# Performance work log

Hardware: AMD Instinct MI355X
Metric: run time of the kernel (lower is better)

## Reference

```python
import jax, jax.numpy as jnp
from jax import lax
import numpy as np

D_MODEL = 1024
BATCH = 8
SEQ = 4096
DEPTH = 1

MEM_LEN = 256
D_MIX = D_MODEL
DSA_HEADS = 8
DSA_HEAD_DIM = 64
IDX_HEADS = 8
IDX_DIM = 32
TOPK_MAX = 256
Q_BLOCK = 128
GLA_HEADS = 4
GLA_DK = 64
GLA_DV = 128
GLA_GATE_RANK = 16
GLA_GATE_TEMP = 16.0
GLA_CHUNK = 64
ROPE_THETA = 500000.0
ROPE_FRACTION = 4
XATTN_HEADS = 4
XATTN_HEAD_DIM = D_MODEL // XATTN_HEADS
PEER_N_KEYS = 128
PEER_N_EXPERTS = PEER_N_KEYS * PEER_N_KEYS
PEER_HEADS = 8
PEER_D_KEY = 256
PEER_TOPK = 16
PEER_BLOCK = 128
LN_EPS = 1e-5
RMS_EPS = 1e-6
DEEPNORM_ALPHA = (2.0 * DEPTH) ** 0.25
DEEPNORM_BETA = (8.0 * DEPTH) ** -0.25
IN_SPLITS = (
    DSA_HEADS * DSA_HEAD_DIM,
    DSA_HEADS * DSA_HEAD_DIM,
    DSA_HEADS * DSA_HEAD_DIM,
    IDX_HEADS * IDX_DIM,
    IDX_DIM,
    IDX_HEADS,
    GLA_HEADS * GLA_DK,
    GLA_HEADS * GLA_DK,
    GLA_HEADS * GLA_DV,
    GLA_GATE_RANK,
    GLA_HEADS * GLA_DV,
)
IN_IS_VALUE = (False, False, True, False, False, False, False, False, True, False, False)
IN_WIDTH = sum(IN_SPLITS)


def layer_norm(x, g, b):
    xf = x.astype(jnp.float32)
    mu = jnp.mean(xf, axis=-1, keepdims=True)
    var = jnp.mean(jnp.square(xf - mu), axis=-1, keepdims=True)
    return ((xf - mu) * lax.rsqrt(var + LN_EPS) * g.astype(jnp.float32) + b.astype(jnp.float32)).astype(x.dtype)


def rms_norm(x, g):
    xf = x.astype(jnp.float32)
    return xf * lax.rsqrt(jnp.mean(jnp.square(xf), axis=-1, keepdims=True) + RMS_EPS) * g.astype(jnp.float32)


def rotary_partial(x, positions):
    d = x.shape[-1]
    r = d // ROPE_FRACTION
    half = r // 2
    inv_freq = ROPE_THETA ** (-jnp.arange(half, dtype=jnp.float32) / half)
    ang = positions.astype(jnp.float32)[..., None] * inv_freq
    cos = jnp.cos(ang)[:, :, None, :]
    sin = jnp.sin(ang)[:, :, None, :]
    xf = x.astype(jnp.float32)
    x1, x2, x_pass = xf[..., :half], xf[..., half:r], xf[..., r:]
    out = jnp.concatenate([x1 * cos - x2 * sin, x2 * cos + x1 * sin, x_pass], axis=-1)
    return out.astype(x.dtype)


def dsa_attention(q, k, v, q_idx, k_idx, w_idx):
    B, S = q.shape[0], q.shape[1]
    n_sel = min(TOPK_MAX, S // 4)
    nb = S // Q_BLOCK

    def to_blocks(a):
        return jnp.moveaxis(a.reshape((B, nb, Q_BLOCK) + a.shape[2:]), 1, 0)

    k_idx_f = k_idx.astype(jnp.float32)
    key_pos = jnp.arange(S)
    b_ix = jnp.arange(B)[:, None, None]
    idx_scale = IDX_DIM ** -0.5
    w_scale = IDX_HEADS ** -0.5
    attn_scale = DSA_HEAD_DIM ** -0.5

    def block(args):
        blk, qb, qib, wb = args
        q_pos = blk * Q_BLOCK + jnp.arange(Q_BLOCK)
        causal = key_pos[None, :] <= q_pos[:, None]
        dots = jnp.einsum('bqhd,bsd->bqhs', qib.astype(jnp.float32), k_idx_f) * idx_scale
        score = jnp.einsum('bqh,bqhs->bqs', wb.astype(jnp.float32) * w_scale, jax.nn.relu(dots))
        score = jnp.where(causal[None], score, -jnp.inf)
        _, sel = lax.top_k(score, n_sel)
        valid = sel <= q_pos[None, :, None]
        k_sel = k[b_ix, sel]
        v_sel = v[b_ix, sel]
        logits = jnp.einsum('bqhd,bqkhd->bqhk', qb.astype(jnp.float32), k_sel.astype(jnp.float32)) * attn_scale
        logits = jnp.where(valid[:, :, None, :], logits, -jnp.inf)
        p = jax.nn.softmax(logits, axis=-1)
        return jnp.einsum('bqhk,bqkhd->bqhd', p.astype(v.dtype), v_sel)

    outs = lax.map(block, (jnp.arange(nb), to_blocks(q), to_blocks(q_idx), to_blocks(w_idx)))
    return jnp.moveaxis(outs, 0, 1).reshape(B, S, DSA_HEADS * DSA_HEAD_DIM)


def gla_chunked(q, k, v, log_a):
    B, S, H, dk = q.shape
    dv = v.shape[-1]
    C = GLA_CHUNK
    N = S // C

    def chunks(a):
        return a.astype(jnp.float32).reshape(B, N, C, H, a.shape[-1]).transpose(0, 3, 1, 2, 4)

    qc = chunks(q) * dk ** -0.5
    kc, vc, ac = chunks(k), chunks(v), chunks(log_a)
    bcum = jnp.cumsum(ac, axis=3)
    b_last = bcum[:, :, :, -1:, :]
    q_dec = qc * jnp.exp(bcum)
    k_inv = kc * jnp.exp(-bcum)
    k_to_end = kc * jnp.exp(b_last - bcum)
    causal = jnp.tril(jnp.ones((C, C), dtype=bool))
    attn = jnp.where(causal, jnp.einsum('bhncd,bhnsd->bhncs', q_dec, k_inv), 0.0)
    o_intra = jnp.einsum('bhncs,bhnse->bhnce', attn, vc)
    chunk_kv = jnp.einsum('bhnsd,bhnse->bhnde', k_to_end, vc)
    chunk_decay = jnp.exp(b_last[:, :, :, 0, :])

    def step(state, inp):
        decay, kv = inp
        return decay[..., None] * state + kv, state

    init = jnp.zeros((B, H, dk, dv), jnp.float32)
    _, prev = lax.scan(step, init, (jnp.moveaxis(chunk_decay, 2, 0), jnp.moveaxis(chunk_kv, 2, 0)))
    prev = jnp.moveaxis(prev, 0, 2)
    o_inter = jnp.einsum('bhncd,bhnde->bhnce', q_dec, prev)
    return (o_intra + o_inter).transpose(0, 2, 3, 1, 4).reshape(B, S, H, dv)


def hybrid_mixer(x, positions, w_in, gate_up, gate_bias, norm_g, w_out):
    B, S, _ = x.shape
    proj = jnp.einsum('bsd,de->bse', x, w_in)
    splits = np.cumsum(IN_SPLITS)[:-1].tolist()
    (q, k, v, q_idx, k_idx, w_idx, g_q, g_k, g_v, g_lr, g_r) = jnp.split(proj, splits, axis=-1)

    def heads(a, n):
        return a.reshape(B, S, n, a.shape[-1] // n)

    q = rotary_partial(heads(q, DSA_HEADS), positions)
    k = rotary_partial(heads(k, DSA_HEADS), positions)
    q_idx = rotary_partial(heads(q_idx, IDX_HEADS), positions)
    k_idx = rotary_partial(k_idx[:, :, None, :], positions)[:, :, 0, :]
    y_dsa = dsa_attention(q, k, heads(v, DSA_HEADS), q_idx, k_idx, w_idx)

    log_a = jax.nn.log_sigmoid((g_lr @ gate_up + gate_bias).astype(jnp.float32)) / GLA_GATE_TEMP
    o = gla_chunked(heads(g_q, GLA_HEADS), heads(g_k, GLA_HEADS), heads(g_v, GLA_HEADS),
                    log_a.reshape(B, S, GLA_HEADS, GLA_DK))
    o = rms_norm(o, norm_g).reshape(B, S, GLA_HEADS * GLA_DV).astype(x.dtype)
    y_gla = o * jax.nn.silu(g_r)

    y = jnp.concatenate([y_dsa, y_gla], axis=-1)
    return y @ w_out


def memory_cross_attention(x, mem, w_q, w_k, w_v, w_o):
    B, S, _ = x.shape
    M = mem.shape[1]
    q = (x @ w_q).reshape(B, S, XATTN_HEADS, XATTN_HEAD_DIM)
    k = (mem @ w_k).reshape(B, M, XATTN_HEADS, XATTN_HEAD_DIM)
    v = (mem @ w_v).reshape(B, M, XATTN_HEADS, XATTN_HEAD_DIM)
    logits = jnp.einsum('bshd,bmhd->bhsm', q.astype(jnp.float32), k.astype(jnp.float32)) * XATTN_HEAD_DIM ** -0.5
    p = jax.nn.softmax(logits, axis=-1).astype(v.dtype)
    o = jnp.einsum('bhsm,bmhd->bshd', p, v).reshape(B, S, D_MODEL)
    return o @ w_o


def peer(x, w_query, sub_keys_1, sub_keys_2, expert_down, expert_up):
    B, S, D = x.shape
    half = PEER_D_KEY // 2
    q = (x @ w_query).reshape(B, S, PEER_HEADS, PEER_D_KEY).astype(jnp.float32)
    s1 = jnp.einsum('bshd,nd->bshn', q[..., :half], sub_keys_1.astype(jnp.float32))
    s2 = jnp.einsum('bshd,nd->bshn', q[..., half:], sub_keys_2.astype(jnp.float32))
    v1, i1 = lax.top_k(s1, PEER_TOPK)
    v2, i2 = lax.top_k(s2, PEER_TOPK)
    n_cand = PEER_TOPK * PEER_TOPK
    cand = (v1[..., :, None] + v2[..., None, :]).reshape(B, S, PEER_HEADS, n_cand)
    cand_idx = (i1[..., :, None] * PEER_N_KEYS + i2[..., None, :]).reshape(B, S, PEER_HEADS, n_cand)
    top_s, pos = lax.top_k(cand, PEER_TOPK)
    experts = jnp.take_along_axis(cand_idx, pos, axis=-1)
    gates = jax.nn.softmax(top_s, axis=-1)

    T = B * S
    nb = T // PEER_BLOCK
    hk = PEER_HEADS * PEER_TOPK
    xb = x.reshape(nb, PEER_BLOCK, D)
    eb = experts.reshape(nb, PEER_BLOCK, hk)
    gb = gates.reshape(nb, PEER_BLOCK, hk)

    def block(args):
        xt, et, gt = args
        u = expert_down[et]
        act = jax.nn.gelu(jnp.einsum('td,tkd->tk', xt, u).astype(jnp.float32), approximate=False)
        vv = expert_up[et]
        return jnp.einsum('tk,tkd->td', (gt * act).astype(xt.dtype), vv)

    y = lax.map(block, (xb, eb, gb))
    return y.reshape(B, S, D)


def setup_inputs(seed: int = 0) -> dict:
    key = jax.random.key(seed)
    ks = jax.random.split(key, 24)
    f32 = jnp.float32
    nrm = lambda k, shape, scale: jax.random.normal(k, shape, f32) * scale
    col_scale = jnp.concatenate([jnp.full((n,), DEEPNORM_BETA if is_v else 1.0, f32)
                                 for n, is_v in zip(IN_SPLITS, IN_IS_VALUE)])
    return {
        "x": nrm(ks[0], (BATCH, SEQ, D_MODEL), 1.0),
        "positions": jnp.broadcast_to(jnp.arange(SEQ, dtype=jnp.int32)[None, :], (BATCH, SEQ)),
        "mem": nrm(ks[1], (BATCH, MEM_LEN, D_MODEL), 1.0),
        "w_in": nrm(ks[2], (DEPTH, D_MODEL, IN_WIDTH), D_MODEL ** -0.5) * col_scale,
        "gla_gate_up": nrm(ks[3], (DEPTH, GLA_GATE_RANK, GLA_HEADS * GLA_DK), GLA_GATE_RANK ** -0.5),
        "gla_gate_bias": nrm(ks[4], (DEPTH, GLA_HEADS * GLA_DK), 0.1),
        "gla_norm_g": 1.0 + nrm(ks[5], (DEPTH, GLA_DV), 0.01),
        "w_out": nrm(ks[6], (DEPTH, D_MIX, D_MODEL), D_MIX ** -0.5) * DEEPNORM_BETA,
        "ln_mix_g": 1.0 + nrm(ks[7], (DEPTH, D_MODEL), 0.01),
        "ln_mix_b": nrm(ks[8], (DEPTH, D_MODEL), 0.01),
        "xattn_w_q": nrm(ks[9], (DEPTH, D_MODEL, D_MODEL), D_MODEL ** -0.5),
        "xattn_w_k": nrm(ks[10], (DEPTH, D_MODEL, D_MODEL), D_MODEL ** -0.5),
        "xattn_w_v": nrm(ks[11], (DEPTH, D_MODEL, D_MODEL), D_MODEL ** -0.5) * DEEPNORM_BETA,
        "xattn_w_o": nrm(ks[12], (DEPTH, D_MODEL, D_MODEL), D_MODEL ** -0.5) * DEEPNORM_BETA,
        "ln_mem_g": 1.0 + nrm(ks[13], (DEPTH, D_MODEL), 0.01),
        "ln_mem_b": nrm(ks[14], (DEPTH, D_MODEL), 0.01),
        "peer_w_query": nrm(ks[15], (DEPTH, D_MODEL, PEER_HEADS * PEER_D_KEY), D_MODEL ** -0.5),
        "peer_sub_keys_1": nrm(ks[16], (DEPTH, PEER_N_KEYS, PEER_D_KEY // 2), (PEER_D_KEY // 2) ** -0.5),
        "peer_sub_keys_2": nrm(ks[17], (DEPTH, PEER_N_KEYS, PEER_D_KEY // 2), (PEER_D_KEY // 2) ** -0.5),
        "peer_expert_down": nrm(ks[18], (DEPTH, PEER_N_EXPERTS, D_MODEL), D_MODEL ** -0.5),
        "peer_expert_up": nrm(ks[19], (DEPTH, PEER_N_EXPERTS, D_MODEL), PEER_HEADS ** -0.5) * DEEPNORM_BETA,
        "ln_ffn_g": 1.0 + nrm(ks[20], (DEPTH, D_MODEL), 0.01),
        "ln_ffn_b": nrm(ks[21], (DEPTH, D_MODEL), 0.01),
    }


def reference(x, positions, mem, w_in, gla_gate_up, gla_gate_bias, gla_norm_g, w_out,
              ln_mix_g, ln_mix_b, xattn_w_q, xattn_w_k, xattn_w_v, xattn_w_o, ln_mem_g, ln_mem_b,
              peer_w_query, peer_sub_keys_1, peer_sub_keys_2, peer_expert_down, peer_expert_up,
              ln_ffn_g, ln_ffn_b):
# ... rest of the reference not shown
```

## Files before the change

kernel.hip:

```cpp
#include <hip/hip_runtime.h>
#include <hip/hip_cooperative_groups.h>
#include <cstdio>
#include <cmath>
namespace cg = cooperative_groups;

#define DI __device__ __forceinline__
typedef short bf16x8 __attribute__((ext_vector_type(8)));
typedef short bf16x4 __attribute__((ext_vector_type(4)));
typedef float f32x16 __attribute__((ext_vector_type(16)));
typedef float f32x4 __attribute__((ext_vector_type(4)));
typedef unsigned u32x4 __attribute__((ext_vector_type(4)));
typedef unsigned u32x2 __attribute__((ext_vector_type(2)));
typedef unsigned short u16;
typedef __bf16 bf2_t __attribute__((ext_vector_type(2)));
typedef float f2_t __attribute__((ext_vector_type(2)));

#define MFMA(a, b, c) __builtin_amdgcn_mfma_f32_32x32x16_bf16((a), (b), (c), 0, 0, 0)

constexpr int T_ = 32768;
constexpr int S_ = 4096;
constexpr int TMW = 2368;
constexpr int TM_Q = 0, TM_K = 512, TM_QI = 1024, TM_KI = 1280, TM_WI = 1312, TM_GLR = 1320, TM_GQ = 1344, TM_GK = 1600, TM_GR = 1856;
constexpr int PROJ_N = 3456;
constexpr float ALPHA = 1.189207115002721f;
// ... 110 lines not shown
#pragma unroll
    for (int rr = 0; rr < 8; ++rr) {
      int kk = (tid >> 6) + 8 * rr;
      float v = (c >= 0) ? W[(size_t)(k0 + kk) * ldn + c] : 0.f;
      tile[kk * 65 + (tid & 63)] = v;
    }
  }
  __syncthreads();
#pragma unroll
  for (int rr = 0; rr < 8; ++rr) {
    int nn = (tid >> 6) + 8 * rr;
    int kk = tid & 63;
    Wt[(size_t)(n0 + nn) * 1024 + k0 + kk] = f2bf(tile[kk * 65 + nn]);
  }
  __syncthreads();
}

DI void phase_prep(const Params& p, char* smem) {
  const size_t gtid = (size_t)blockIdx.x * blockDim.x + threadIdx.x;
  const size_t gn = (size_t)gridDim.x * blockDim.x;
  char* ws = p.ws;
  cvt_stream(p.x, (u16*)(ws + OFF_XB), (size_t)T_ * 1024, gtid, gn);
  cvt_stream(p.mem, (u16*)(ws + OFF_MEMB), (size_t)2048 * 1024, gtid, gn);
  {
    const int lane = threadIdx.x & 63;
    const int gw = (int)(gtid >> 6), nw = (int)(gn >> 6);
    for (int r = gw; r < 2 * 16384; r += nw) {
      const int tbl = r >> 14, row = r & 16383;
      const float* src = (tbl ? p.ex_up : p.ex_down) + (size_t)row * 1024 + lane * 16;
      f32x4 v[4]; float mx = 0.f;
#pragma unroll
      for (int c = 0; c < 4; ++c) {
        v[c] = *reinterpret_cast<const f32x4*>(src + c * 4);
#pragma unroll
        for (int k = 0; k < 4; ++k) mx = fmaxf(mx, fabsf(v[c][k]));
      }
#pragma unroll
      for (int d = 32; d >= 1; d >>= 1) mx = fmaxf(mx, __shfl_xor(mx, d));
      float sc = (mx > 0.f) ? exp2f(floorf(log2f(224.f / mx))) : 1.f;
      u32x4 o;
#pragma unroll
      for (int c = 0; c < 4; ++c) {
        int t = __builtin_amdgcn_cvt_pk_fp8_f32(v[c][0] * sc, v[c][1] * sc, 0, false);
        t = __builtin_amdgcn_cvt_pk_fp8_f32(v[c][2] * sc, v[c][3] * sc, t, true);
        o[c] = (unsigned)t;
      }
      *reinterpret_cast<u32x4*>(ws + (tbl ? OFF_EXU : OFF_EXD) + (size_t)row * 1024 + lane * 16) = o;
      if (lane == 0) ((float*)(ws + OFF_ESC))[r] = 1.f / sc;
    }
  }
  cvt_stream(p.sk1, (u16*)(ws + OFF_SK), (size_t)128 * 128, gtid, gn);
  cvt_stream(p.sk2, (u16*)(ws + OFF_SK) + 128 * 128, (size_t)128 * 128, gtid, gn);
  float* tile = (float*)smem;
  const int n_win = 54 * 16, n_sq = 256, n_pq = 512;
  const int total = n_win + 5 * n_sq + n_pq;
  for (int t = blockIdx.x; t < total; t += gridDim.x) {
    if (t < n_win) {
      transpose_tile<true>(p.w_in, 3384, (u16*)(ws + OFF_WIN), (t & 15) * 64, (t >> 4) * 64, tile);
    } else if (t < n_win + 5 * n_sq) {
      int u = t - n_win; int which = u >> 8; int r = u & 255;
      const float* W = which == 0 ? p.w_out : which == 1 ? p.wq : which == 2 ? p.wk : which == 3 ? p.wv : p.wo;
      size_t off = which == 0 ? OFF_WOUT : which == 1 ? OFF_WQ : which == 2 ? OFF_WK : which == 3 ? OFF_WV : OFF_WO;
      transpose_tile<false>(W, 1024, (u16*)(ws + off), (r & 15) * 64, (r >> 4) * 64, tile);
    } else {
      int r = t - n_win - 5 * n_sq;
      transpose_tile<false>(p.w_pq, 2048, (u16*)(ws + OFF_WPQ), (r & 15) * 64, (r >> 4) * 64, tile);
    }
  }
}

#define WAIT_V(n) asm volatile("s_waitcnt vmcnt(%0)" ::"n"(n) : "memory")
#define RAW_BARRIER() do { asm volatile("s_waitcnt lgkmcnt(0)" ::: "memory"); __builtin_amdgcn_s_barrier(); asm volatile("" ::: "memory"); } while (0)
constexpr int G_STAGE = 384 * 128;
DI void gemm_tile(const u16* __restrict__ X, int ldx, const u16* __restrict__ Wt, int ldw, int K, char* smem,
                  f32x16 (&acc)[2][2]) {
  const int tid = threadIdx.x, lane = tid & 63, wave = tid >> 6;
  const int fw = wave & 1, tq = wave >> 1, lr = lane & 31, lh = lane >> 5;
#pragma unroll
  for (int a = 0; a < 2; ++a)
#pragma unroll
    for (int b = 0; b < 2; ++b) acc[a][b] = zero16();
  const int nk = K / 64;
  const u16* src[6];
#pragma unroll
  for (int i = 0; i < 6; ++i) {
    const int R = 8 * (wave + 8 * i) + (lane >> 3);
    const int c = (lane & 7) ^ ((R >> 1) & 7);
    src[i] = (i < 4) ? (X + (size_t)R * ldx + c * 8) : (Wt + (size_t)(R - 256) * ldw + c * 8);
  }
#define GLDS_STAGE(slot, kt) do { _Pragma("unroll") for (int i = 0; i < 6; ++i) \
    __builtin_amdgcn_global_load_lds((const unsigned*)(src[i] + (kt) * 64), (__attribute__((address_space(3))) unsigned*)(smem + (slot) * G_STAGE + (wave + 8 * i) * 1024), 16, 0, 0); } while (0)
  int offA[2], offB[2], xa[2], xb[2];
#pragma unroll
  for (int ft = 0; ft < 2; ++ft) { const int R = 256 + fw * 64 + ft * 32 + lr; offA[ft] = R * 128; xa[ft] = (R >> 1) & 7; }
#pragma unroll
  for (int tt = 0; tt < 2; ++tt) { const int R = tq * 64 + tt * 32 + lr; offB[tt] = R * 128; xb[tt] = (R >> 1) & 7; }
  GLDS_STAGE(0, 0); GLDS_STAGE(1, 1); WAIT_V(6); RAW_BARRIER();
  int cur = 0;
  for (int kt = 0; kt < nk; ++kt) {
    const int nxt = (cur >= 1) ? cur - 1 : 2;
    if (kt + 2 < nk) GLDS_STAGE(nxt, kt + 2);
    __builtin_amdgcn_sched_barrier(0);
    const char* st = smem + cur * G_STAGE;
#pragma unroll
    for (int ks = 0; ks < 4; ++ks) {
      bf16x8 a[2], b[2];
#pragma unroll
      for (int ft = 0; ft < 2; ++ft) a[ft] = *reinterpret_cast<const bf16x8*>(st + offA[ft] + (((ks * 2 + lh) ^ xa[ft]) << 4));
#pragma unroll
      for (int tt = 0; tt < 2; ++tt) b[tt] = *reinterpret_cast<const bf16x8*>(st + offB[tt] + (((ks * 2 + lh) ^ xb[tt]) << 4));
#pragma unroll
      for (int ft = 0; ft < 2; ++ft)
#pragma unroll
        for (int tt = 0; tt < 2; ++tt) acc[ft][tt] = MFMA(a[ft], b[tt], acc[ft][tt]);
    }
    if (kt + 2 < nk) { WAIT_V(6); } else { WAIT_V(0); }
    RAW_BARRIER();
    cur = (cur == 2) ? 0 : cur + 1;
  }
#undef GLDS_STAGE
}

DI void epi_inproj(const Params& p, int tok0, int f0, f32x16 (&acc)[2][2]) {
  const int tid = threadIdx.x, lane = tid & 63, wave = tid >> 6;
  const int fw = wave & 1, tq = wave >> 1, lr = lane & 31, lh = lane >> 5;
  const int fbase = f0 + fw * 64;
  if (fbase >= 3392) return;
  u16* tm = (u16*)(p.ws + OFF_TM);
#pragma unroll
  for (int tt = 0; tt < 2; ++tt) {
    const int tok = tok0 + tq * 64 + tt * 32 + lr;
    const float posf = (float)p.positions[tok];
    const int bb = tok >> 12, ss = tok & 4095;
    if (fbase < 1024) {
#pragma unroll
      for (int r = 0; r < 4; ++r) {
        float j = (float)(4 * lh + r);
        float inv = exp2f(-j * (18.931568569324174f / 8.0f));
        float sn, cs; sincos_rad(posf * inv, sn, cs);
        float x1 = acc[0][tt][r], x2 = acc[0][tt][r + 4];
        acc[0][tt][r] = x1 * cs - x2 * sn;
        acc[0][tt][r + 4] = x2 * cs + x1 * sn;
      }
      if (fbase < 512) {
#pragma unroll
        for (int ft = 0; ft < 2; ++ft)
#pragma unroll
          for (int g = 0; g < 4; ++g)
            st4bf(tm + (size_t)tok * TMW + fbase + ft * 32 + 8 * g + 4 * lh, acc[ft][tt][4 * g], acc[ft][tt][4 * g + 1], acc[ft][tt][4 * g + 2], acc[ft][tt][4 * g + 3]);
      } else {
        u16* kfr = (u16*)(p.ws + OFF_KFR);
        const int head = (fbase - 512) >> 6, gt = ss >> 5;
#pragma unroll
        for (int ft = 0; ft < 2; ++ft)
#pragma unroll
          for (int g = 0; g < 4; ++g) {
            const int ks = ft * 2 + (g >> 1), lane2 = (g & 1) * 32 + lr;
            st4bf(kfr + ((((size_t)(bb * 8 + head) * 128 + gt) * 4 + ks) * 64 + lane2) * 8 + 4 * lh, acc[ft][tt][4 * g], acc[ft][tt][4 * g + 1], acc[ft][tt][4 * g + 2], acc[ft][tt][4 * g + 3]);
          }
      }
    } else if (fbase < 1536) {
      u16* vfr = (u16*)(p.ws + OFF_VT);
      const int head = (fbase - 1024) >> 6, gt = ss >> 5;
      const int s = lr >> 4, r16 = lr & 15, j = 4 * (r16 >> 3) + (r16 & 3), lh2 = (r16 >> 2) & 1;
#pragma unroll
      for (int ft = 0; ft < 2; ++ft)
#pragma unroll
        for (int i = 0; i < 16; ++i) {
          const int lane2 = lh2 * 32 + crow(i, lh);
          vfr[((((((size_t)(bb * 8 + head) * 128 + gt) * 2 + ft) * 2 + s) * 64 + lane2) * 8) + j] = f2bf(acc[ft][tt][i]);
        }
    } else if (fbase >= 2368 && fbase < 2880) {
      u16* vt = (u16*)(p.ws + OFF_GVT);
      const int fo = fbase - 2368;
#pragma unroll
      for (int ft = 0; ft < 2; ++ft)
#pragma unroll
        for (int i = 0; i < 16; ++i) {
          int feat = fo + ft * 32 + crow(i, lh);
          vt[((size_t)bb * 512 + feat) * 4096 + ss] = f2bf(acc[ft][tt][i]);
        }
    } else {
      int colbase;
      if (fbase < 1856) {
#pragma unroll
        for (int ft = 0; ft < 2; ++ft) {
          const bool rot = (fbase < 1792) || (ft == 0);
#pragma unroll
          for (int r = 0; r < 4; ++r) {
            float v = acc[ft][tt][r];
            float o = __shfl_xor(v, 32);
            float inv = exp2f(-(float)r * (18.931568569324174f / 4.0f));
            float sn, cs; sincos_rad(posf * inv, sn, cs);
            float res = (lh == 0) ? (v * cs - o * sn) : (v * cs + o * sn);
            acc[ft][tt][r] = rot ? res : v;
          }
        }
        colbase = fbase - 512;
      } else if (fbase < 2368) {
        colbase = fbase - 512;
      } else {
        colbase = fbase - 1024;
      }
#pragma unroll
      for (int ft = 0; ft < 2; ++ft)
#pragma unroll
        for (int g = 0; g < 4; ++g)
          st4bf(tm + (size_t)tok * TMW + colbase + ft * 32 + 8 * g + 4 * lh, acc[ft][tt][4 * g], acc[ft][tt][4 * g + 1], acc[ft][tt][4 * g + 2], acc[ft][tt][4 * g + 3]);
    }
  }
}

DI void phase_inproj(const Params& p, char* smem) {
  const int n_in = 128 * 27;
  const int total = n_in + 128;
  const u16* xb = (const u16*)(p.ws + OFF_XB);
  const u16* memb = (const u16*)(p.ws + OFF_MEMB);
  const int tid = threadIdx.x, lane = tid & 63, wave = tid >> 6;
  const int fw = wave & 1, tq = wave >> 1, lr = lane & 31, lh = lane >> 5;
  for (int t = blockIdx.x; t < total; t += gridDim.x) {
    f32x16 acc[2][2];
    if (t < n_in) {
      int mt = t / 27, nt = t % 27;
      gemm_tile(xb + (size_t)mt * 256 * 1024, 1024, (const u16*)(p.ws + OFF_WIN) + (size_t)nt * 128 * 1024, 1024, 1024, smem, acc);
      epi_inproj(p, mt * 256, nt * 128, acc);
    } else {
      int u = t - n_in; int which = u >> 6; int r = u & 63; int mt = r >> 3, nt = r & 7;
      const u16* W = (const u16*)(p.ws + (which == 0 ? OFF_WK : OFF_WV));
      gemm_tile(memb + (size_t)mt * 256 * 1024, 1024, W + (size_t)nt * 128 * 1024, 1024, 1024, smem, acc);
#pragma unroll
      for (int tt = 0; tt < 2; ++tt) {
        const int tok = mt * 256 + tq * 64 + tt * 32 + lr;
        const int bb = tok >> 8, mm = tok & 255, hh = nt >> 1, kt = mm >> 5;
        if (which == 0) {
          u16* mk = (u16*)(p.ws + OFF_MEMK);
#pragma unroll
          for (int ft = 0; ft < 2; ++ft)
#pragma unroll
            for (int g = 0; g < 4; ++g) {
              const int ks = (nt & 1) * 8 + fw * 4 + ft * 2 + (g >> 1), lane2 = (g & 1) * 32 + lr;
              st4bf(mk + ((((size_t)(bb * 4 + hh) * 8 + kt) * 16 + ks) * 64 + lane2) * 8 + 4 * lh, acc[ft][tt][4 * g], acc[ft][tt][4 * g + 1], acc[ft][tt][4 * g + 2], acc[ft][tt][4 * g + 3]);
            }
        } else {
          u16* mv = (u16*)(p.ws + OFF_MEMVT);
          const int s = lr >> 4, r16 = lr & 15, j = 4 * (r16 >> 3) + (r16 & 3), lh2 = (r16 >> 2) & 1;
#pragma unroll
          for (int ft = 0; ft < 2; ++ft) {
            const int dt = (nt & 1) * 4 + fw * 2 + ft;
#pragma unroll
            for (int i = 0; i < 16; ++i) {
              const int lane2 = lh2 * 32 + crow(i, lh);
              mv[((((((size_t)(bb * 4 + hh) * 8 + dt) * 8 + kt) * 2 + s) * 64 + lane2) * 8) + j] = f2bf(acc[ft][tt][i]);
            }
          }
        }
      }
    }
  }
}

DI void idx_scores(const bf16x8 (&qf)[8][2], const float (&wq)[8], bf16x8 k0, bf16x8 k1, float (&sc)[16]) {
#pragma unroll
  for (int i = 0; i < 16; ++i) sc[i] = 0.f;
#pragma unroll
  for (int hd = 0; hd < 8; ++hd) {
    f32x16 a = zero16();
    a = MFMA(k0, qf[hd][0], a);
    a = MFMA(k1, qf[hd][1], a);
#pragma unroll
    for (int i = 0; i < 16; ++i) sc[i] = fmaf(wq[hd], fmaxf(a[i], 0.f), sc[i]);
  }
}

DI void load_idx_q(const u16* tm, int tok, int lh, bf16x8 (&qf)[8][2], float (&wq)[8]) {
  const u16* row = tm + (size_t)tok * TMW;
#pragma unroll
  for (int hd = 0; hd < 8; ++hd)
#pragma unroll
    for (int ks = 0; ks < 2; ++ks) qf[hd][ks] = ldg8(row + TM_QI + hd * 32 + ks * 16 + lh * 8);
  bf16x8 w8 = ldg8(row + TM_WI);
#pragma unroll
  for (int hd = 0; hd < 8; ++hd) wq[hd] = bf2f((u16)w8[hd]) * 0.0625f;
}

DI int wave_incl_scan(int v, int lane) {
#pragma unroll
  for (int d = 1; d < 64; d <<= 1) {
    int t = __shfl_up(v, d);
    if (lane >= d) v += t;
  }
  return v;
}

DI void dsa_thr_item(const Params& p, int b, int qblk, char* smem) {
  unsigned* hist = (unsigned*)smem;
  unsigned* pref = (unsigned*)(smem + 32768);
  int* rank = (int*)(smem + 32768 + 128);
  const u16* tm = (const u16*)(p.ws + OFF_TM);
  const int tid = threadIdx.x, lane = tid & 63, wave = tid >> 6, lr = lane & 31, lh = lane >> 5;
  const int q0 = qblk * 32;
  u16* qi = (u16*)(smem + 33280);
  for (int i = tid; i < 32 * 32; i += 512) {
    int q = i >> 5, ch = i & 31;
    *reinterpret_cast<u32x4*>(qi + q * 264 + ch * 8) = *reinterpret_cast<const u32x4*>(tm + (size_t)(b * S_ + q0 + q) * TMW + TM_QI + ch * 8);
  }
  float wq[8];
  {
    bf16x8 w8 = ldg8(tm + (size_t)(b * S_ + q0 + lr) * TMW + TM_WI);
#pragma unroll
    for (int hd = 0; hd < 8; ++hd) wq[hd] = bf2f((u16)w8[hd]) * 0.0625f;
  }
  const u16* qil = qi + lr * 264 + lh * 8;
  if (tid < 32) { pref[tid] = 0u; rank[tid] = min(256, q0 + tid + 1); }
  for (int pass = 0; pass < 4; ++pass) {
    for (int i = tid; i < 8192; i += 512) hist[i] = 0u;
    __syncthreads();
    const int shift = 24 - 8 * pass;
    const unsigned mypref = pref[lr];
    const u16* kib = tm + (size_t)(b * S_ + lr) * TMW + TM_KI + lh * 8;
    bf16x8 kn0, kn1;
    {
      const int kt0 = min(wave, qblk);
      kn0 = ldg8(kib + (size_t)(kt0 * 32) * TMW); kn1 = ldg8(kib + (size_t)(kt0 * 32) * TMW + 16);
    }
    for (int kt = wave; kt <= qblk; kt += 8) {
      const bf16x8 k0 = kn0, k1 = kn1;
      {
        const int ktn = min(kt + 8, qblk);
        kn0 = ldg8(kib + (size_t)(ktn * 32) * TMW); kn1 = ldg8(kib + (size_t)(ktn * 32) * TMW + 16);
      }
      float sc[16];
#pragma unroll
      for (int i = 0; i < 16; ++i) sc[i] = 0.f;
#pragma unroll
      for (int hd = 0; hd < 8; ++hd) {
        f32x16 a = zero16();
        a = MFMA(k0, *reinterpret_cast<const bf16x8*>(qil + hd * 32), a);
        a = MFMA(k1, *reinterpret_cast<const bf16x8*>(qil + hd * 32 + 16), a);
#pragma unroll
        for (int i = 0; i < 16; ++i) sc[i] = fmaf(wq[hd], fmaxf(a[i], 0.f), sc[i]);
      }
#pragma unroll
      for (int i = 0; i < 16; ++i) {
        int kp = kt * 32 + crow(i, lh);
        unsigned ky = fkey(sc[i]);
        unsigned hi = (ky >> shift);
        if (kp <= q0 + lr && (hi >> 8) == mypref) atomicAdd(&hist[(hi & 255u) * 32 + lr], 1u);
      }
    }
    __syncthreads();
#pragma unroll 1
    for (int qq = 0; qq < 4; ++qq) {
      const int q = wave * 4 + qq;
      const int rk = rank[q];
      int c[4];
#pragma unroll
      for (int j = 0; j < 4; ++j) c[j] = (int)hist[(255 - 4 * lane - j) * 32 + q];
      int s = c[0] + c[1] + c[2] + c[3];
      int P = wave_incl_scan(s, lane);
      int excl = P - s;
      if (P >= rk && excl < rk) {
        int cum = excl; int bin = 0; int nr = 1; bool found = false;
#pragma unroll
        for (int j = 0; j < 4; ++j) {
          if (!found && cum + c[j] >= rk) { bin = 255 - 4 * lane - j; nr = rk - cum; found = true; }
          if (!found) cum += c[j];
        }
        pref[q] = (pref[q] << 8) | (unsigned)bin;
        rank[q] = nr;
      }
    }
    __syncthreads();
  }
  if (tid < 32) ((unsigned*)(p.ws + OFF_THR))[b * S_ + q0 + tid] = pref[tid];
  __syncthreads();
}

DI void dsa_attn_item(const Params& p, int b, int qblk, char* smem) {
  u16* maskbuf = (u16*)smem;
  u16* qi = (u16*)(smem + 4096);
  const u16* tm = (const u16*)(p.ws + OFF_TM);
  const u16* vfr = (const u16*)(p.ws + OFF_VT) + ((size_t)(b * 8 + (threadIdx.x >> 6)) * 128) * 2048 + (threadIdx.x & 63) * 8;
  const u16* kfr = (const u16*)(p.ws + OFF_KFR) + ((size_t)(b * 8 + (threadIdx.x >> 6)) * 128) * 2048 + (threadIdx.x & 63) * 8;
  const unsigned* thr = (const unsigned*)(p.ws + OFF_THR);
  const int tid = threadIdx.x, lane = tid & 63, wave = tid >> 6, lr = lane & 31, lh = lane >> 5;
  const int q0 = qblk * 32;
  const int head = wave;
  const int qtok = b * S_ + q0 + lr;
  bf16x8 Qf[4];
#pragma unroll
  for (int ks = 0; ks < 4; ++ks) {
    bf16x8 raw = ldg8(tm + (size_t)qtok * TMW + TM_Q + head * 64 + ks * 16 + lh * 8);
    float f[8];
#pragma unroll
    for (int j = 0; j < 8; ++j) f[j] = bf2f((u16)raw[j]) * 0.125f;
    Qf[ks] = pack8(f[0], f[1], f[2], f[3], f[4], f[5], f[6], f[7]);
  }
  f32x16 O[2];
  O[0] = zero16(); O[1] = zero16();
  float mrun = -INFINITY, lrun = 0.f;
  const unsigned thrq = thr[qtok];
  const int nchunks = (q0 + 31) / 256 + 1;
  for (int i = tid; i < 32 * 32; i += 512) {
    int q = i >> 5, ch = i & 31;
    *reinterpret_cast<u32x4*>(qi + q * 264 + ch * 8) = *reinterpret_cast<const u32x4*>(tm + (size_t)(b * S_ + q0 + q) * TMW + TM_QI + ch * 8);
  }
  float* wqs = (float*)(smem + 4096 + 32 * 264 * 2);
  if (tid < 256) wqs[tid] = bf2f(tm[(size_t)(b * S_ + q0 + (tid & 31)) * TMW + TM_WI + (tid >> 5)]) * 0.0625f;
  __syncthreads();
  const u16* qil = qi + lr * 264 + lh * 8;
  const u16* kibase = tm + (size_t)(b * S_ + lr) * TMW + TM_KI + lh * 8;
  bf16x8 Kf[4], Kn[4];
#pragma unroll
  for (int ks = 0; ks < 4; ++ks) Kf[ks] = ldg8(kfr + ks * 512);
  bf16x8 ki0, ki1;
  {
    const int kt0 = min(wave, qblk);
    ki0 = ldg8(kibase + (size_t)(kt0 * 32) * TMW); ki1 = ldg8(kibase + (size_t)(kt0 * 32) * TMW + 16);
  }
  for (int c = 0; c < nchunks; ++c) {
    const int buf = c & 1;
    {
      const int key0 = (c * 8 + wave) * 32;
      unsigned bits = 0u;
      const bf16x8 k0 = ki0, k1 = ki1;
      {
        const int ktn = min((c + 1) * 8 + wave, qblk);
        ki0 = ldg8(kibase + (size_t)(ktn * 32) * TMW); ki1 = ldg8(kibase + (size_t)(ktn * 32) * TMW + 16);
      }
      if (key0 <= q0 + 31) {
        float sc[16];
#pragma unroll
        for (int i = 0; i < 16; ++i) sc[i] = 0.f;
#pragma unroll 2
        for (int hd = 0; hd < 8; ++hd) {
          f32x16 a = zero16();
          a = MFMA(k0, *reinterpret_cast<const bf16x8*>(qil + hd * 32), a);
          a = MFMA(k1, *reinterpret_cast<const bf16x8*>(qil + hd * 32 + 16), a);
          const float wh = wqs[hd * 32 + lr];
#pragma unroll
          for (int i = 0; i < 16; ++i) sc[i] = fmaf(wh, fmaxf(a[i], 0.f), sc[i]);
        }
        __builtin_amdgcn_sched_barrier(0);
#pragma unroll
        for (int i = 0; i < 16; ++i) {
          int kp = key0 + crow(i, lh);
          if (kp <= q0 + lr && fkey(sc[i]) >= thrq) bits |= (1u << i);
        }
      }
      maskbuf[(buf * 8 + wave) * 64 + lane] = (u16)bits;
    }
    __syncthreads();
#pragma unroll 1
    for (int t8 = 0; t8 < 8; ++t8) {
      const int g = c * 8 + t8;
      if (g > qblk) break;
      {
        const int gn = min(g + 1, qblk);
        const u16* kr = kfr + (size_t)gn * 2048;
#pragma unroll
        for (int ks = 0; ks < 4; ++ks) Kn[ks] = ldg8(kr + ks * 512);
      }
      bf16x8 Vf[2][2];
#pragma unroll
      for (int dt = 0; dt < 2; ++dt)
#pragma unroll
        for (int s = 0; s < 2; ++s) Vf[dt][s] = ldg8(vfr + (size_t)g * 2048 + (dt * 2 + s) * 512);
      const unsigned bits = maskbuf[(buf * 8 + t8) * 64 + lane];
      f32x16 Sx = zero16();
#pragma unroll
      for (int ks = 0; ks < 4; ++ks) Sx = MFMA(Kf[ks], Qf[ks], Sx);
      float mt = -INFINITY;
#pragma unroll
      for (int i = 0; i < 16; ++i) mt = ((bits >> i) & 1u) ? fmaxf(mt, Sx[i]) : mt;
      mt = fmaxf(mt, __shfl_xor(mt, 32));
      const float mnew = fmaxf(mrun, mt);
      const float msafe = (mnew == -INFINITY) ? 0.f : mnew;
      const float alpha = __expf(mrun - msafe);
      float pv[16]; float ps = 0.f;
#pragma unroll
      for (int i = 0; i < 16; ++i) { pv[i] = ((bits >> i) & 1u) ? __expf(Sx[i] - msafe) : 0.f; ps += pv[i]; }
      lrun = lrun * alpha + ps;
      mrun = mnew;
      if (__builtin_amdgcn_ballot_w64(alpha != 1.f) != 0ull) {
#pragma unroll
        for (int dt = 0; dt < 2; ++dt)
#pragma unroll
          for (int i = 0; i < 16; ++i) O[dt][i] *= alpha;
      }
      bf16x8 Pf[2];
#pragma unroll
      for (int s = 0; s < 2; ++s) Pf[s] = pack8(pv[8 * s], pv[8 * s + 1], pv[8 * s + 2], pv[8 * s + 3], pv[8 * s + 4], pv[8 * s + 5], pv[8 * s + 6], pv[8 * s + 7]);
#pragma unroll
      for (int dt = 0; dt < 2; ++dt)
#pragma unroll
        for (int s = 0; s < 2; ++s) O[dt] = MFMA(Vf[dt][s], Pf[s], O[dt]);
#pragma unroll
      for (int ks = 0; ks < 4; ++ks) Kf[ks] = Kn[ks];
    }
  }
  u16* y = (u16*)(p.ws + OFF_XB);
  {
    float lt = lrun + __shfl_xor(lrun, 32);
    float inv = 1.f / lt;
#pragma unroll
    for (int dt = 0; dt < 2; ++dt)
#pragma unroll
      for (int g = 0; g < 4; ++g)
        st4bf(y + (size_t)qtok * 1024 + head * 64 + dt * 32 + 8 * g + 4 * lh, O[dt][4 * g] * inv, O[dt][4 * g + 1] * inv, O[dt][4 * g + 2] * inv, O[dt][4 * g + 3] * inv);
  }
  __syncthreads();
}

DI void gla_bcum(const Params& p, int b, int h, int n, float* bc, float* glr_s, float* segtot) {
  const u16* tm = (const u16*)(p.ws + OFF_TM);
  const int tid = threadIdx.x;
  const int tok0 = b * S_ + n * 64;
  for (int i = tid; i < 1024; i += 512) glr_s[i] = bf2f(tm[(size_t)(tok0 + (i >> 4)) * TMW + TM_GLR + (i & 15)]);
  const int d = tid & 63, cgp = tid >> 6;
  float gu[16];
#pragma unroll
  for (int j = 0; j < 16; ++j) gu[j] = p.gate_up[j * 256 + h * 64 + d];
  const float bias = p.gate_bias[h * 64 + d];
  __syncthreads();
  float v[8]; float run = 0.f;
#pragma unroll
  for (int r = 0; r < 8; ++r) {
    const int c = cgp * 8 + r;
    float z = bias;
#pragma unroll
    for (int j = 0; j < 16; ++j) z = fmaf(glr_s[c * 16 + j], gu[j], z);
    float la = (fminf(z, 0.f) - log1pf(__expf(-fabsf(z)))) * 0.0625f;
    run += la; v[r] = run;
  }
  segtot[cgp * 64 + d] = run;
  __syncthreads();
  float off = 0.f;
#pragma unroll
  for (int g = 0; g < 8; ++g) off += (g < cgp) ? segtot[g * 64 + d] : 0.f;
#pragma unroll
  for (int r = 0; r < 8; ++r) bc[(cgp * 8 + r) * 64 + d] = off + v[r];
  __syncthreads();
}

DI void gla_g1_item(const Params& p, int item, char* smem) {
  float* bc = (float*)smem;
  float* glr_s = (float*)(smem + 16384);
  float* segtot = (float*)(smem + 20480);
  u16* KeT = (u16*)(smem + 22528);
  const int b = item >> 8, h = (item >> 6) & 3, n = item & 63;
  const u16* tm = (const u16*)(p.ws + OFF_TM);
  const u16* gvT = (const u16*)(p.ws + OFF_GVT);
  const int tid = threadIdx.x, lane = tid & 63, wave = tid >> 6, lr = lane & 31, lh = lane >> 5;
  const int tok0 = b * S_ + n * 64;
  u16 kraw[8];
  {
    const int d = tid & 63, cgp = tid >> 6;
#pragma unroll
    for (int r = 0; r < 8; ++r) kraw[r] = tm[(size_t)(tok0 + cgp * 8 + r) * TMW + TM_GK + h * 64 + d];
  }
  bf16x8 afr[4];
  {
    const int et = wave & 3;
    const u16* arow = gvT + ((size_t)b * 512 + h * 128 + et * 32 + lr) * 4096 + n * 64 + lh * 8;
#pragma unroll
    for (int ks = 0; ks < 4; ++ks) afr[ks] = ldg8(arow + ks * 16);
  }
  gla_bcum(p, b, h, n, bc, glr_s, segtot);
  {
    const int d = tid & 63, cgp = tid >> 6;
    const float blast = bc[63 * 64 + d];
    {
      float* bcg = (float*)(p.ws + OFF_BCG) + (size_t)item * 4096;
#pragma unroll
      for (int r = 0; r < 8; ++r) bcg[(cgp * 8 + r) * 64 + d] = bc[(cgp * 8 + r) * 64 + d];
    }
    float f[8];
#pragma unroll
    for (int r = 0; r < 8; ++r) {
      const int c = cgp * 8 + r;
      float kv = bf2f(kraw[r]);
      f[r] = kv * __expf(blast - bc[c * 64 + d]);
    }
    *reinterpret_cast<bf16x8*>(KeT + d * 72 + cgp * 8) = pack8(f[0], f[1], f[2], f[3], f[4], f[5], f[6], f[7]);
    if (cgp == 0) ((float*)(p.ws + OFF_DECAY))[item * 64 + d] = __expf(blast);
  }
  __syncthreads();
  {
    const int et = wave & 3, dtl = wave >> 2;
    f32x16 acc = zero16();
#pragma unroll
    for (int ks = 0; ks < 4; ++ks) {
      bf16x8 a = afr[ks];
      bf16x8 bb = *reinterpret_cast<const bf16x8*>(KeT + (dtl * 32 + lr) * 72 + ks * 16 + lh * 8);
      acc = MFMA(a, bb, acc);
    }
    float* kvT = (float*)(p.ws + OFF_KVT);
#pragma unroll
    for (int i = 0; i < 16; ++i) kvT[((size_t)item * 128 + et * 32 + crow(i, lh)) * 64 + dtl * 32 + lr] = acc[i];
  }
  __syncthreads();
}

DI void gla_scan(const Params& p) {
  const float* kvT = (const float*)(p.ws + OFF_KVT);
  const float* decay = (const float*)(p.ws + OFF_DECAY);
  u16* prev = (u16*)(p.ws + OFF_PREV);
  const int gtid = blockIdx.x * blockDim.x + threadIdx.x;
  const int gn = gridDim.x * blockDim.x;
  for (int u = gtid; u < 32 * 2048; u += gn) {
    const int bh = u >> 11, rem = u & 2047, e = rem >> 4, d4 = (rem & 15) * 4;
    f32x4 st = {0.f, 0.f, 0.f, 0.f};
#pragma unroll 4
    for (int n = 0; n < 64; ++n) {
      const int item = bh * 64 + n;
      st4bf(prev + ((size_t)item * 128 + e) * 64 + d4, st[0], st[1], st[2], st[3]);
      f32x4 dc = *reinterpret_cast<const f32x4*>(decay + item * 64 + d4);
      f32x4 kv = *reinterpret_cast<const f32x4*>(kvT + ((size_t)item * 128 + e) * 64 + d4);
      st = dc * st + kv;
    }
  }
}

DI void gla_g3_item(const Params& p, int item, char* smem) {
  float* red = (float*)smem;
  const int b = item >> 8, h = (item >> 6) & 3, n = item & 63;
  const u16* tm = (const u16*)(p.ws + OFF_TM);
  const u16* gvT = (const u16*)(p.ws + OFF_GVT);
  const u16* prev = (const u16*)(p.ws + OFF_PREV);
  const float* bcg = (const float*)(p.ws + OFF_BCG) + (size_t)item * 4096;
  const int tid = threadIdx.x, lane = tid & 63, wave = tid >> 6, lr = lane & 31, lh = lane >> 5;
  const int tok0 = b * S_ + n * 64;
  const int et = wave & 3, ct = wave >> 2;
  bf16x8 qraw[4], kraw[2][4], sfr[4];
  bf16x4 vlo[2][2], vhi[2][2];
  f32x4 bq[4][2];
  {
    const u16* vrow0 = gvT + ((size_t)b * 512 + h * 128 + et * 32 + lr) * 4096 + n * 64 + 4 * lh;
    const u16* srow0 = prev + ((size_t)item * 128 + et * 32 + lr) * 64 + lh * 8;
#pragma unroll
    for (int ks = 0; ks < 4; ++ks) {
      qraw[ks] = ldg8(tm + (size_t)(tok0 + ct * 32 + lr) * TMW + TM_GQ + h * 64 + ks * 16 + lh * 8);
      kraw[0][ks] = ldg8(tm + (size_t)(tok0 + lr) * TMW + TM_GK + h * 64 + ks * 16 + lh * 8);
      kraw[1][ks] = ldg8(tm + (size_t)(tok0 + ct * 32 + lr) * TMW + TM_GK + h * 64 + ks * 16 + lh * 8);
      sfr[ks] = ldg8(srow0 + ks * 16);
      bq[ks][0] = *reinterpret_cast<const f32x4*>(bcg + (ct * 32 + lr) * 64 + ks * 16 + lh * 8);
      bq[ks][1] = *reinterpret_cast<const f32x4*>(bcg + (ct * 32 + lr) * 64 + ks * 16 + lh * 8 + 4);
    }
#pragma unroll
    for (int st = 0; st < 2; ++st)
#pragma unroll
      for (int s2 = 0; s2 < 2; ++s2) {
        const u16* vp = vrow0 + (st * ct) * 32 + 16 * s2;
        vlo[st][s2] = *reinterpret_cast<const bf16x4*>(vp);
        vhi[st][s2] = *reinterpret_cast<const bf16x4*>(vp + 8);
      }
  }
  bf16x8 Qd[4];
#pragma unroll
  for (int ks = 0; ks < 4; ++ks) {
    float f[8];
#pragma unroll
    for (int j = 0; j < 8; ++j) f[j] = bf2f((u16)qraw[ks][j]) * 0.125f * __expf(bq[ks][j >> 2][j & 3]);
    Qd[ks] = pack8(f[0], f[1], f[2], f[3], f[4], f[5], f[6], f[7]);
  }
  f32x16 O = zero16();
#pragma unroll
  for (int st = 0; st < 2; ++st) {
    if (st <= ct) {
      f32x16 A = zero16();
      const int s = st * 32 + lr;
#pragma unroll
      for (int ks = 0; ks < 4; ++ks) {
        f32x4 b0 = (st == 1) ? bq[ks][0] : *reinterpret_cast<const f32x4*>(bcg + s * 64 + ks * 16 + lh * 8);
        f32x4 b1 = (st == 1) ? bq[ks][1] : *reinterpret_cast<const f32x4*>(bcg + s * 64 + ks * 16 + lh * 8 + 4);
        float f[8];
#pragma unroll
        for (int j = 0; j < 8; ++j) f[j] = bf2f((u16)kraw[st][ks][j]) * __expf(-((j < 4) ? b0[j & 3] : b1[j & 3]));
        bf16x8 Ki = pack8(f[0], f[1], f[2], f[3], f[4], f[5], f[6], f[7]);
        A = MFMA(Ki, Qd[ks], A);
      }
      float pv[16];
#pragma unroll
      for (int i = 0; i < 16; ++i) pv[i] = (st * 32 + crow(i, lh) <= ct * 32 + lr) ? A[i] : 0.f;
#pragma unroll
      for (int s2 = 0; s2 < 2; ++s2) {
        bf16x8 Pf = pack8(pv[8 * s2], pv[8 * s2 + 1], pv[8 * s2 + 2], pv[8 * s2 + 3], pv[8 * s2 + 4], pv[8 * s2 + 5], pv[8 * s2 + 6], pv[8 * s2 + 7]);
        O = MFMA(cat44(vlo[st][s2], vhi[st][s2]), Pf, O);
      }
    }
  }
#pragma unroll
  for (int ks = 0; ks < 4; ++ks) O = MFMA(sfr[ks], Qd[ks], O);
  float ss = 0.f;
#pragma unroll
  for (int i = 0; i < 16; ++i) ss += O[i] * O[i];
  ss += __shfl_xor(ss, 32);
  if (lh == 0) red[(ct * 4 + et) * 32 + lr] = ss;
  __syncthreads();
  const float tot = red[(ct * 4 + 0) * 32 + lr] + red[(ct * 4 + 1) * 32 + lr] + red[(ct * 4 + 2) * 32 + lr] + red[(ct * 4 + 3) * 32 + lr];
  const float rinv = rsqrtf(tot * (1.f / 128.f) + 1e-6f);
  const int tok = tok0 + ct * 32 + lr;
  u16* y = (u16*)(p.ws + OFF_XB);
#pragma unroll
  for (int g = 0; g < 4; ++g) {
    const int e0 = et * 32 + 8 * g + 4 * lh;
    u32x2 gr = *reinterpret_cast<const u32x2*>(tm + (size_t)tok * TMW + TM_GR + h * 128 + e0);
    f32x4 ng = *reinterpret_cast<const f32x4*>(p.norm_g + e0);
    float grv[4] = {bflo(gr[0]), bfhi(gr[0]), bflo(gr[1]), bfhi(gr[1])};
    float o[4];
#pragma unroll
    for (int r = 0; r < 4; ++r) {
      float sl = grv[r] / (1.f + __expf(-grv[r]));
      o[r] = O[4 * g + r] * rinv * ng[r] * sl;
    }
    st4bf(y + (size_t)tok * 1024 + 512 + h * 128 + e0, o[0], o[1], o[2], o[3]);
  }
  __syncthreads();
}

template <int MODE>
DI void phase_gemm(const Params& p, const u16* X, const u16* Wt, int N, const float* resid, float* outf, u16* outb, int ldo, char* smem) {
  const int ntn = N / 128;
  const int total = 128 * ntn;
  const int tid = threadIdx.x, lane = tid & 63, wave = tid >> 6;
  const int fw = wave & 1, tq = wave >> 1, lr = lane & 31, lh = lane >> 5;
  for (int t = blockIdx.x; t < total; t += gridDim.x) {
    const int mt = t / ntn, nt = t % ntn;
    f32x16 acc[2][2];
    gemm_tile(X + (size_t)mt * 256 * 1024, 1024, Wt + (size_t)nt * 128 * 1024, 1024, 1024, smem, acc);
#pragma unroll
    for (int tt = 0; tt < 2; ++tt) {
      const int tok = mt * 256 + tq * 64 + tt * 32 + lr;
#pragma unroll
      for (int ft = 0; ft < 2; ++ft)
#pragma unroll
        for (int g = 0; g < 4; ++g) {
          const int f = nt * 128 + fw * 64 + ft * 32 + 8 * g + 4 * lh;
          if (MODE == 0) {
            f32x4 r = *reinterpret_cast<const f32x4*>(resid + (size_t)tok * 1024 + f);
            f32x4 o;
#pragma unroll
            for (int k = 0; k < 4; ++k) o[k] = ALPHA * r[k] + acc[ft][tt][4 * g + k];
            *reinterpret_cast<f32x4*>(outf + (size_t)tok * 1024 + f) = o;
          } else if (MODE == 1) {
            st4bf(outb + (size_t)tok * ldo + f, acc[ft][tt][4 * g], acc[ft][tt][4 * g + 1], acc[ft][tt][4 * g + 2], acc[ft][tt][4 * g + 3]);
          } else {
            const int hh = f >> 8, fh = f & 255, ks = fh >> 4, lane2 = ((fh >> 3) & 1) * 32 + lr;
            st4bf(outb + ((((size_t)(tok >> 5) * 4 + hh) * 16 + ks) * 64 + lane2) * 8 + 4 * lh, acc[ft][tt][4 * g], acc[ft][tt][4 * g + 1], acc[ft][tt][4 * g + 2], acc[ft][tt][4 * g + 3]);
          }
        }
    }
  }
}

DI void phase_ln(const Params& p, float* h, u16* hb, const float* g, const float* bta) {
  const int lane = threadIdx.x & 63;
  const int gw = (blockIdx.x * blockDim.x + threadIdx.x) >> 6;
  const int nw = (gridDim.x * blockDim.x) >> 6;
  for (int row = gw; row < T_; row += nw) {
    float* r = h + (size_t)row * 1024;
    f32x4 v[4]; float s = 0.f;
#pragma unroll
    for (int c = 0; c < 4; ++c) { v[c] = *reinterpret_cast<const f32x4*>(r + c * 256 + lane * 4); s += v[c][0] + v[c][1] + v[c][2] + v[c][3]; }
    const float mean = wave_sum(s) * (1.f / 1024.f);
    float q = 0.f;
#pragma unroll
    for (int c = 0; c < 4; ++c)
#pragma unroll
      for (int k = 0; k < 4; ++k) { float d = v[c][k] - mean; q += d * d; }
    const float rstd = rsqrtf(wave_sum(q) * (1.f / 1024.f) + 1e-5f);
#pragma unroll
    for (int c = 0; c < 4; ++c) {
      f32x4 gg = *reinterpret_cast<const f32x4*>(g + c * 256 + lane * 4);
      f32x4 bb = *reinterpret_cast<const f32x4*>(bta + c * 256 + lane * 4);
      f32x4 o;
#pragma unroll
      for (int k = 0; k < 4; ++k) o[k] = (v[c][k] - mean) * rstd * gg[k] + bb[k];
      *reinterpret_cast<f32x4*>(r + c * 256 + lane * 4) = o;
      st4bf(hb + (size_t)row * 1024 + c * 256 + lane * 4, o[0], o[1], o[2], o[3]);
    }
  }
}

DI void phase_xattn(const Params& p) {
  const u16* qx = (const u16*)(p.ws + OFF_QX);
  const u16* mk = (const u16*)(p.ws + OFF_MEMK);
  const u16* mv = (const u16*)(p.ws + OFF_MEMVT);
  u16* ox = (u16*)(p.ws + OFF_OX);
  const int lane = threadIdx.x & 63, lr = lane & 31, lh = lane >> 5;
  const int gw = (blockIdx.x * blockDim.x + threadIdx.x) >> 6;
  const int nw = (gridDim.x * blockDim.x) >> 6;
  for (int it = gw; it < 8 * 4 * 128; it += nw) {
    const int qt = it & 127, h = (it >> 7) & 3, b = it >> 9;
    const int tok = b * S_ + qt * 32 + lr;
    f32x16 Sx[8];
#pragma unroll
    for (int kt = 0; kt < 8; ++kt) Sx[kt] = zero16();
    const u16* qrow = qx + (((size_t)(b * 128 + qt) * 4 + h) * 16) * 512 + lane * 8;
    const u16* krow = mk + (((size_t)(b * 4 + h) * 8) * 16) * 512 + lane * 8;
#pragma unroll 2
// ... 391 lines not shown
```

Measured before the change: 3.777 ms.

## Rewrite indexer ReLU-weighted score via abs identity and prefetch V tiles

The indexer score sum_h w_h*relu(a_h) is rewritten as 0.5*sum_h w_h*a_h + 0.5*sum_h w_h*|a_h|. The linear part is computed by one extra MFMA pair against a precomputed weighted-sum query row stored in shared memory. The smem row stride is widened to hold that row. This replaces max+fma with abs-folded fma, which may save VALU work but adds MFMAs and a bf16 rounding of the combined query, which can perturb top-k threshold selection. Separately, V fragments in the sparse attention loop are now double-buffered like K so the loads for the next tile overlap the current compute.

```diff
diff --git a/kernel.hip b/kernel.hip
--- a/kernel.hip
+++ b/kernel.hip
@@ -436,7 +436,7 @@
   u16* qi = (u16*)(smem + 33280);
   for (int i = tid; i < 32 * 32; i += 512) {
     int q = i >> 5, ch = i & 31;
-    *reinterpret_cast<u32x4*>(qi + q * 264 + ch * 8) = *reinterpret_cast<const u32x4*>(tm + (size_t)(b * S_ + q0 + q) * TMW + TM_QI + ch * 8);
+    *reinterpret_cast<u32x4*>(qi + q * 296 + ch * 8) = *reinterpret_cast<const u32x4*>(tm + (size_t)(b * S_ + q0 + q) * TMW + TM_QI + ch * 8);
   }
   float wq[8];
   {
@@ -444,7 +444,15 @@
 #pragma unroll
     for (int hd = 0; hd < 8; ++hd) wq[hd] = bf2f((u16)w8[hd]) * 0.0625f;
   }
-  const u16* qil = qi + lr * 264 + lh * 8;
+  __syncthreads();
+  for (int i = tid; i < 32 * 32; i += 512) {
+    const int q = i >> 5, d = i & 31;
+    float acc = 0.f;
+#pragma unroll
+    for (int hd = 0; hd < 8; ++hd) acc = fmaf(bf2f(tm[(size_t)(b * S_ + q0 + q) * TMW + TM_WI + hd]) * 0.0625f, bf2f(qi[q * 296 + hd * 32 + d]), acc);
+    qi[q * 296 + 256 + d] = f2bf(acc);
+  }
+  const u16* qil = qi + lr * 296 + lh * 8;
   if (tid < 32) { pref[tid] = 0u; rank[tid] = min(256, q0 + tid + 1); }
   for (int pass = 0; pass < 4; ++pass) {
     for (int i = tid; i < 8192; i += 512) hist[i] = 0u;
@@ -464,15 +472,21 @@
         kn0 = ldg8(kib + (size_t)(ktn * 32) * TMW); kn1 = ldg8(kib + (size_t)(ktn * 32) * TMW + 16);
       }
       float sc[16];
-#pragma unroll
-      for (int i = 0; i < 16; ++i) sc[i] = 0.f;
+      {
+        f32x16 a = zero16();
+        a = MFMA(k0, *reinterpret_cast<const bf16x8*>(qil + 256), a);
+        a = MFMA(k1, *reinterpret_cast<const bf16x8*>(qil + 256 + 16), a);
+#pragma unroll
+        for (int i = 0; i < 16; ++i) sc[i] = 0.5f * a[i];
+      }
 #pragma unroll
       for (int hd = 0; hd < 8; ++hd) {
         f32x16 a = zero16();
         a = MFMA(k0, *reinterpret_cast<const bf16x8*>(qil + hd * 32), a);
         a = MFMA(k1, *reinterpret_cast<const bf16x8*>(qil + hd * 32 + 16), a);
-#pragma unroll
-        for (int i = 0; i < 16; ++i) sc[i] = fmaf(wq[hd], fmaxf(a[i], 0.f), sc[i]);
+        const float wh = 0.5f * wq[hd];
+#pragma unroll
+        for (int i = 0; i < 16; ++i) sc[i] = fmaf(fabsf(a[i]), wh, sc[i]);
       }
 #pragma unroll
       for (int i = 0; i < 16; ++i) {
@@ -537,16 +551,29 @@
   const int nchunks = (q0 + 31) / 256 + 1;
   for (int i = tid; i < 32 * 32; i += 512) {
     int q = i >> 5, ch = i & 31;
-    *reinterpret_cast<u32x4*>(qi + q * 264 + ch * 8) = *reinterpret_cast<const u32x4*>(tm + (size_t)(b * S_ + q0 + q) * TMW + TM_QI + ch * 8);
-  }
-  float* wqs = (float*)(smem + 4096 + 32 * 264 * 2);
+    *reinterpret_cast<u32x4*>(qi + q * 296 + ch * 8) = *reinterpret_cast<const u32x4*>(tm + (size_t)(b * S_ + q0 + q) * TMW + TM_QI + ch * 8);
+  }
+  float* wqs = (float*)(smem + 4096 + 32 * 296 * 2);
   if (tid < 256) wqs[tid] = bf2f(tm[(size_t)(b * S_ + q0 + (tid & 31)) * TMW + TM_WI + (tid >> 5)]) * 0.0625f;
   __syncthreads();
-  const u16* qil = qi + lr * 264 + lh * 8;
+  for (int i = tid; i < 32 * 32; i += 512) {
+    const int q = i >> 5, d = i & 31;
+    float acc = 0.f;
+#pragma unroll
+    for (int hd = 0; hd < 8; ++hd) acc = fmaf(bf2f(tm[(size_t)(b * S_ + q0 + q) * TMW + TM_WI + hd]) * 0.0625f, bf2f(qi[q * 296 + hd * 32 + d]), acc);
+    qi[q * 296 + 256 + d] = f2bf(acc);
+  }
+  __syncthreads();
+  const u16* qil = qi + lr * 296 + lh * 8;
   const u16* kibase = tm + (size_t)(b * S_ + lr) * TMW + TM_KI + lh * 8;
   bf16x8 Kf[4], Kn[4];
 #pragma unroll
   for (int ks = 0; ks < 4; ++ks) Kf[ks] = ldg8(kfr + ks * 512);
+  bf16x8 Vf[2][2], Vn[2][2];
+#pragma unroll
+  for (int dt = 0; dt < 2; ++dt)
+#pragma unroll
+    for (int s = 0; s < 2; ++s) Vf[dt][s] = ldg8(vfr + (dt * 2 + s) * 512);
   bf16x8 ki0, ki1;
   {
     const int kt0 = min(wave, qblk);
@@ -564,16 +591,21 @@
       }
       if (key0 <= q0 + 31) {
         float sc[16];
-#pragma unroll
-        for (int i = 0; i < 16; ++i) sc[i] = 0.f;
+        {
+          f32x16 a = zero16();
+          a = MFMA(k0, *reinterpret_cast<const bf16x8*>(qil + 256), a);
+          a = MFMA(k1, *reinterpret_cast<const bf16x8*>(qil + 256 + 16), a);
+#pragma unroll
+          for (int i = 0; i < 16; ++i) sc[i] = 0.5f * a[i];
+        }
 #pragma unroll 2
         for (int hd = 0; hd < 8; ++hd) {
           f32x16 a = zero16();
           a = MFMA(k0, *reinterpret_cast<const bf16x8*>(qil + hd * 32), a);
           a = MFMA(k1, *reinterpret_cast<const bf16x8*>(qil + hd * 32 + 16), a);
-          const float wh = wqs[hd * 32 + lr];
-#pragma unroll
-          for (int i = 0; i < 16; ++i) sc[i] = fmaf(wh, fmaxf(a[i], 0.f), sc[i]);
+          const float wh = 0.5f * wqs[hd * 32 + lr];
+#pragma unroll
+          for (int i = 0; i < 16; ++i) sc[i] = fmaf(fabsf(a[i]), wh, sc[i]);
         }
         __builtin_amdgcn_sched_barrier(0);
 #pragma unroll
@@ -594,12 +626,12 @@
         const u16* kr = kfr + (size_t)gn * 2048;
 #pragma unroll
         for (int ks = 0; ks < 4; ++ks) Kn[ks] = ldg8(kr + ks * 512);
-      }
-      bf16x8 Vf[2][2];
-#pragma unroll
-      for (int dt = 0; dt < 2; ++dt)
-#pragma unroll
-        for (int s = 0; s < 2; ++s) Vf[dt][s] = ldg8(vfr + (size_t)g * 2048 + (dt * 2 + s) * 512);
+#pragma unroll
+        for (int dt = 0; dt < 2; ++dt)
+#pragma unroll
+          for (int s = 0; s < 2; ++s) Vn[dt][s] = ldg8(vfr + (size_t)gn * 2048 + (dt * 2 + s) * 512);
+      }
+
       const unsigned bits = maskbuf[(buf * 8 + t8) * 64 + lane];
       f32x16 Sx = zero16();
 #pragma unroll
@@ -631,6 +663,10 @@
         for (int s = 0; s < 2; ++s) O[dt] = MFMA(Vf[dt][s], Pf[s], O[dt]);
 #pragma unroll
       for (int ks = 0; ks < 4; ++ks) Kf[ks] = Kn[ks];
+#pragma unroll
+      for (int dt = 0; dt < 2; ++dt)
+#pragma unroll
+        for (int s = 0; s < 2; ++s) Vf[dt][s] = Vn[dt][s];
     }
   }
   u16* y = (u16*)(p.ws + OFF_XB);
```

Measured after the change: 3.699 ms. -2.1%, faster.
